# Optimization experiments

Measured on AMD Instinct MI355X. Metric: run time of the kernel, lower is better.

## Reference

```python
"""Hybrid streaming-encoder trunk: 2 layers of parallel gated token mixers + squared-ReLU MLP.

Per layer (pre-RMSNorm, plain residual adds):
  h = RMSNorm(x)
  z = h @ W_in + b_in, with columns split into
      [rglru_x | rglru_gelu_gate | conv_B | conv_C | conv_x | merge_gate_A | merge_gate_B]
  branch A (Griffin recurrent block): causal depthwise conv(width 4) -> RG-LRU (forward scan)
           -> * GeLU(gate) -> project to D_MODEL
  branch B (short gated conv): B * causal_dwconv3(C * x_c) -> project to D_MODEL
  merged = sigmoid(g_A) * A + sigmoid(g_B) * B ; x = x + merged @ W_o
  x = x + relu(RMSNorm(x) @ W_1)^2 @ W_2
final RMSNorm.

Inputs: x (BATCH, SEQ, D_MODEL) float32 plus per-layer parameters stacked on a leading DEPTH axis.
Output: (BATCH, SEQ, D_MODEL).
All mixers are strictly causal per frame, hence chunk-causal for CHUNK-sized chunks.
"""
import jax, jax.numpy as jnp
from jax import lax
import numpy as np

D_MODEL = 2048
BATCH = 4
SEQ = 4096
DEPTH = 2

D_RNN = 2048
LRU_BLOCKS = 8
LRU_BLOCK_W = D_RNN // LRU_BLOCKS
LRU_C = 8.0
CONV_A_WIDTH = 4
D_CONV = 2048
CONV_B_WIDTH = 3
D_FF = 4 * D_MODEL
EPS = 1e-6

SPLIT_SIZES = (D_RNN, D_RNN, D_CONV, D_CONV, D_CONV, D_MODEL, D_MODEL)
SPLIT_POINTS = tuple(int(v) for v in np.cumsum(SPLIT_SIZES)[:-1])
N_IN = int(sum(SPLIT_SIZES))


def _rmsnorm(x, g):
    xf = x.astype(jnp.float32)
    y = xf * lax.rsqrt(jnp.mean(xf * xf, axis=-1, keepdims=True) + EPS)
    return (y * g.astype(jnp.float32)).astype(x.dtype)


def _causal_dwconv(x, w):
    k, c = w.shape
    return lax.conv_general_dilated(
        x, w[:, None, :].astype(x.dtype), window_strides=(1,), padding=[(k - 1, 0)],
        dimension_numbers=("NWC", "WIO", "NWC"), feature_group_count=c)


def _lru_combine(left, right):
    a_l, b_l = left
    a_r, b_r = right
    return a_l * a_r, a_r * b_l + b_r


def _rg_lru(x, wr, br, wi, bi, lam):
    bsz, s, c = x.shape
    xb = x.reshape(bsz, s, LRU_BLOCKS, LRU_BLOCK_W)
    r = jax.nn.sigmoid(jnp.einsum("bsnh,nhk->bsnk", xb, wr) + br).reshape(bsz, s, c)
    i = jax.nn.sigmoid(jnp.einsum("bsnh,nhk->bsnk", xb, wi) + bi).reshape(bsz, s, c)
    log_a = -LRU_C * r.astype(jnp.float32) * jax.nn.softplus(-lam.astype(jnp.float32))
    a = jnp.exp(log_a)
    mult = jnp.sqrt(-jnp.expm1(2.0 * log_a))
    b = mult * (i * x).astype(jnp.float32)
    _, h = lax.associative_scan(_lru_combine, (a, b), axis=1)
    return h.astype(x.dtype)


def _layer(x, g1, w_in, b_in, conv_a_w, conv_a_b, lru_wr, lru_br, lru_wi, lru_bi, lru_lam,
           conv_b_w, w_pa, w_pb, w_o, g2, w_mlp1, w_mlp2):
    h = _rmsnorm(x, g1)
    z = jnp.einsum("bsd,dn->bsn", h, w_in) + b_in
    xa, ya, cb, cc, cx, ga, gb = jnp.split(z, SPLIT_POINTS, axis=-1)
    xa = _causal_dwconv(xa, conv_a_w) + conv_a_b
    xa = _rg_lru(xa, lru_wr, lru_br, lru_wi, lru_bi, lru_lam)
    out_a = jnp.einsum("bsc,cd->bsd", xa * jax.nn.gelu(ya), w_pa)
    out_b = jnp.einsum("bsc,cd->bsd", cb * _causal_dwconv(cc * cx, conv_b_w), w_pb)
    merged = jax.nn.sigmoid(ga) * out_a + jax.nn.sigmoid(gb) * out_b
    x = x + jnp.einsum("bsd,de->bse", merged, w_o)
    h2 = _rmsnorm(x, g2)
    u = jnp.square(jax.nn.relu(jnp.einsum("bsd,df->bsf", h2, w_mlp1)))
    return x + jnp.einsum("bsf,fd->bsd", u, w_mlp2)


def setup_inputs(seed: int = 0) -> dict:
    key = jax.random.key(seed)
    ks = jax.random.split(key, 24)
    f32 = jnp.float32
    L = DEPTH

    def nrm(k, shape, scale):
        return jax.random.normal(k, shape, f32) * scale

    u = jax.random.uniform(ks[10], (L, D_RNN), f32, minval=0.9, maxval=0.999)
    p = u ** (1.0 / LRU_C)
    lru_lam = jnp.log(p) - jnp.log1p(-p)
    return {
        "x": nrm(ks[0], (BATCH, SEQ, D_MODEL), 1.0),
        "norm1_g": 1.0 + nrm(ks[1], (L, D_MODEL), 0.02),
        "w_in": nrm(ks[2], (L, D_MODEL, N_IN), D_MODEL ** -0.5),
        "b_in": nrm(ks[3], (L, N_IN), 0.02),
        "conv_a_w": nrm(ks[4], (L, CONV_A_WIDTH, D_RNN), CONV_A_WIDTH ** -0.5),
        "conv_a_b": nrm(ks[5], (L, D_RNN), 0.02),
        "lru_wr": nrm(ks[6], (L, LRU_BLOCKS, LRU_BLOCK_W, LRU_BLOCK_W), LRU_BLOCK_W ** -0.5),
        "lru_br": nrm(ks[7], (L, LRU_BLOCKS, LRU_BLOCK_W), 0.02),
        "lru_wi": nrm(ks[8], (L, LRU_BLOCKS, LRU_BLOCK_W, LRU_BLOCK_W), LRU_BLOCK_W ** -0.5),
        "lru_bi": nrm(ks[9], (L, LRU_BLOCKS, LRU_BLOCK_W), 0.02),
        "lru_lam": lru_lam,
        "conv_b_w": nrm(ks[11], (L, CONV_B_WIDTH, D_CONV), CONV_B_WIDTH ** -0.5),
        "w_pa": nrm(ks[12], (L, D_RNN, D_MODEL), D_RNN ** -0.5),
        "w_pb": nrm(ks[13], (L, D_CONV, D_MODEL), D_CONV ** -0.5),
        "w_o": nrm(ks[14], (L, D_MODEL, D_MODEL), D_MODEL ** -0.5),
        "norm2_g": 1.0 + nrm(ks[15], (L, D_MODEL), 0.02),
        "w_mlp1": nrm(ks[16], (L, D_MODEL, D_FF), D_MODEL ** -0.5),
        "w_mlp2": nrm(ks[17], (L, D_FF, D_MODEL), D_FF ** -0.5),
        "final_g": 1.0 + nrm(ks[18], (D_MODEL,), 0.02),
    }


def reference(x, norm1_g, w_in, b_in, conv_a_w, conv_a_b, lru_wr, lru_br, lru_wi, lru_bi,
              lru_lam, conv_b_w, w_pa, w_pb, w_o, norm2_g, w_mlp1, w_mlp2, final_g):
    for l in range(DEPTH):
        x = _layer(x, norm1_g[l], w_in[l], b_in[l], conv_a_w[l], conv_a_b[l], lru_wr[l], lru_br[l],
                   lru_wi[l], lru_bi[l], lru_lam[l], conv_b_w[l], w_pa[l], w_pb[l], w_o[l],
                   norm2_g[l], w_mlp1[l], w_mlp2[l])
    return _rmsnorm(x, final_g)
```

## Files before the change

kernel.hip:

```cpp
#include <hip/hip_runtime.h>
#include <hip/hip_cooperative_groups.h>
#include <cstdio>
#include <cstdint>
namespace cg = cooperative_groups;

#define LAS __attribute__((address_space(3)))
typedef unsigned short bf16_t;
typedef short bf16x8 __attribute__((ext_vector_type(8)));
typedef float f32x4 __attribute__((ext_vector_type(4)));
typedef float f32x2 __attribute__((ext_vector_type(2)));
typedef unsigned u32x4 __attribute__((ext_vector_type(4)));
typedef unsigned u32x2 __attribute__((ext_vector_type(2)));

constexpr int M = 16384, D = 2048, NIN = 14336, FF = 8192, SEQ = 4096, DEPTH = 2;
constexpr float EPS = 1e-6f;
constexpr float LOG2E = 1.4426950408889634f;

constexpr size_t MiB = 1u << 20;
constexpr size_t WS_SS = 65536;
constexpr size_t WS_C8 = 1 * MiB;
constexpr size_t WS_W = 2 * MiB, LW = 146 * MiB;
constexpr size_t OW_IN = 0, OW_G = 56 * MiB, OW_PA = 58 * MiB, OW_PB = 66 * MiB, OW_O = 74 * MiB, OW_1 = 82 * MiB, OW_2 = 114 * MiB;
constexpr size_t WS_Z = 296 * MiB;
constexpr size_t SEC = (size_t)M * D;
// ... 59 lines not shown
#define XCD_BAR_WORDS 3456
#define XB_SPIN_CAP (1u << 22)
__device__ __forceinline__ unsigned xb_ld(unsigned* p)              { return __hip_atomic_load(p, __ATOMIC_RELAXED, __HIP_MEMORY_SCOPE_AGENT); }
__device__ __forceinline__ unsigned xb_add(unsigned* p, unsigned v) { return __hip_atomic_fetch_add(p, v, __ATOMIC_RELAXED, __HIP_MEMORY_SCOPE_AGENT); }
__device__ __forceinline__ unsigned xb_xcc_id() { return (unsigned)__builtin_amdgcn_s_getreg((3 << 11) | 20) & 0xFu; }
#define XB_SPIN(cond, bar) do { unsigned _sp = 0; while (cond) { __builtin_amdgcn_s_sleep(1); \
    if ((++_sp & 255u) == 0u) { if (xb_ld(&(bar)[XB_TMO])) break; if (_sp > XB_SPIN_CAP) { atomicAdd(&(bar)[XB_TMO], 1u); break; } } } } while (0)
struct XcdBarrier { unsigned* bar; unsigned x; volatile LAS unsigned* st; int wave; };
__device__ __forceinline__ XcdBarrier xcd_barrier_post(unsigned* bar, volatile LAS unsigned* st) {
    XcdBarrier b; b.bar = bar; b.x = xb_xcc_id(); b.st = st; b.wave = 0;
    return b;
}
__device__ __forceinline__ void xcd_barrier_complete(unsigned* bar, unsigned x, unsigned& nloc, unsigned& nx) {
    const unsigned G = gridDim.x * gridDim.y * gridDim.z;
    unsigned sum, cnt, mine, sp = 0u;
    for (;;) {
        sum = 0u; cnt = 0u; mine = 0u;
#pragma unroll
        for (unsigned j = 0; j < 16; ++j) { const unsigned c = xb_ld(&bar[XB_XCNT(j)]); sum += c; cnt += (c > 0u) ? 1u : 0u; mine = (j == x) ? c : mine; }
        if (sum == G) break;
        __builtin_amdgcn_s_sleep(1);
        if ((++sp & 255u) == 0u) { if (xb_ld(&bar[XB_TMO])) break; if (sp > XB_SPIN_CAP) { atomicAdd(&bar[XB_TMO], 1u); break; } }
    }
    nloc = mine > 0u ? mine : 1u; nx = cnt > 0u ? cnt : 1u;
}
__device__ __forceinline__ void xcd_barrier(const XcdBarrier& b) {
    asm volatile("s_waitcnt vmcnt(0)" ::: "memory");
    __syncthreads();
    if (b.wave == 0 && lane_id() == 0) {
        unsigned* bar = b.bar;
        __builtin_amdgcn_s_waitcnt(0);
        unsigned nloc = b.st[0], nx = b.st[1];
        if (nloc == 0u) { xcd_barrier_complete(bar, b.x, nloc, nx); b.st[0] = nloc; b.st[1] = nx; }
        const unsigned old = xb_add(&bar[XB_XSUB(b.x)], 1u);
        const unsigned gen = old / nloc;
        if (old + 1u == (gen + 1u) * nloc) {
            __builtin_amdgcn_fence(__ATOMIC_RELEASE, "agent");
            asm volatile("s_waitcnt vmcnt(0)" ::: "memory");
            const unsigned og = xb_add(&bar[XB_TOP], 1u);
            const unsigned tg = og / nx;
            if (og + 1u == (tg + 1u) * nx) xb_add(&bar[XB_TOPGEN], 1u);
            else XB_SPIN(xb_ld(&bar[XB_TOPGEN]) == tg, bar);
            __builtin_amdgcn_fence(__ATOMIC_ACQUIRE, "agent");
            xb_add(&bar[XB_XGEN(b.x)], 1u);
            asm volatile("s_waitcnt vmcnt(0)" ::: "memory");
        } else {
            XB_SPIN(xb_ld(&bar[XB_XGEN(b.x)]) == gen, bar);
            __builtin_amdgcn_fence(__ATOMIC_ACQUIRE, "agent");
            asm volatile("s_waitcnt vmcnt(0)" ::: "memory");
        }
    }
    __syncthreads();
}

#define XB_LSUB(j)  (4096 + 64 * (j))
#define XB_LGEN(j)  (5120 + 64 * (j))
__device__ __forceinline__ void xcd_local_barrier(const XcdBarrier& b) {
    asm volatile("s_waitcnt vmcnt(0)" ::: "memory");
    __syncthreads();
    if (b.wave == 0 && lane_id() == 0) {
        unsigned* bar = b.bar;
        __builtin_amdgcn_s_waitcnt(0);
        const unsigned nloc = b.st[0];
        const unsigned old = xb_add(&bar[XB_LSUB(b.x)], 1u);
        const unsigned gen = old / nloc;
        if (old + 1u == (gen + 1u) * nloc) xb_add(&bar[XB_LGEN(b.x)], 1u);
        else XB_SPIN(xb_ld(&bar[XB_LGEN(b.x)]) == gen, bar);
        __builtin_amdgcn_fence(__ATOMIC_ACQUIRE, "agent");
        asm volatile("s_waitcnt vmcnt(0)" ::: "memory");
    }
    __syncthreads();
}

namespace pg8 {
constexpr int BM = 256, BK = 64, HALF = 128, HTB = HALF * BK * 2, STAGE_BYTES = 8 * HTB, NXCD = 8, WGM = 4;
__host__ __device__ __forceinline__ int lds_byte(int r, int c) { const int st = (r >> 4) * 2 + (c >> 5), rr = r & 15, cc = c & 31, ob = rr * 64 + cc * 2; return st * 1024 + (ob ^ (((ob >> 9) & 1) << 5)); }
__host__ __device__ __forceinline__ void stage_rc(int b, int& R, int& C) { const int st = b / 1024, sb = b % 1024, swz = sb ^ (((sb >> 9) & 1) << 5); R = (st >> 1) * 16 + swz / 64; C = (st & 1) * 32 + (swz % 64) / 2; }
__host__ __device__ __forceinline__ int perm32(int rho) { const int n = rho >> 4, i = rho & 15; return 8 * (i >> 2) + 4 * n + (i & 3); }

struct Unit { int pm, pn; };
struct Gemm { const bf16_t* A; const bf16_t* Bt; int lda, K, ash, amul; const bf16_t* A2; const bf16_t* Bt2; };

struct StaticOrder {
    int nM, nN, nwg, G, c; bool revr; bool pmajor;
    __device__ void init(int M_, int N_, int G_, int c_, bool pmajor_ = false) { nM = M_ / BM; nN = N_ / BM; nwg = nM * nN; G = G_; c = c_; pmajor = pmajor_; revr = false; }
    __device__ bool next(int i, Unit& u) const {
        if ((long)i * G + c >= nwg) return false;
        const int nR = nwg / G; const int ii = (revr && nwg % G == 0) ? (nR - 1 - i) : i;
        const long L = (long)ii * G + c;
        int wgid = (int)L; { const int q = nwg / NXCD, r = nwg % NXCD, xcd = wgid % NXCD, off = wgid / NXCD; wgid = (xcd < r ? xcd * (q + 1) : r * (q + 1) + (xcd - r) * q) + off; }
        const int nig = WGM * nN, gid = wgid / nig, fm = gid * WGM, gsz = (nM - fm) < WGM ? (nM - fm) : WGM;
        const int w = wgid % nig;
        if (pmajor) { u.pn = w % nN; u.pm = fm + w / nN; } else { u.pm = fm + (w % gsz); u.pn = w / gsz; }
        return true;
    }
};

template <class Epi, int NSEG = 1>
__device__ __forceinline__ void gemm_phase(LAS unsigned char* lds, const Gemm g, const StaticOrder& S, const Epi& E, int wave_s) {
    int tid = wave_s * 64 + lane_id(); asm volatile("" : "+v"(tid));
    const int wid = __builtin_amdgcn_readfirstlane(tid >> 6), lane = tid & 63, wr = wid >> 2, wc = wid & 3, fr = lane & 15, fq = lane >> 4;
    const int K = g.K, nt = K / BK, lda = g.lda;
    unsigned voffA[2], voffB[2];
#pragma unroll
    for (int i = 0; i < 2; ++i) { int R, C; stage_rc(tid * 16 + i * 8192, R, C); const int Rb = Epi::PERM ? ((R & ~31) + perm32(R & 31)) : R;
        voffA[i] = (unsigned)(R * lda + C) * 2u; voffB[i] = (unsigned)(Rb * K + C) * 2u; }
    const size_t kstep = (size_t)(BK * 2);
    const size_t hstepA = (size_t)HALF * lda * 2, hstepB = (size_t)HALF * K * 2;
    const size_t tstepA = 2 * hstepA, tstepB = 2 * hstepB;
    const unsigned ldsw = (unsigned)wid * 1024u;
    const int aoff = lds_byte(wr * 64 + fr, fq * 8), boff = lds_byte(wc * 32 + fr, fq * 8);
#define PG8_SA(b, h) (((b) * 2 + (h)) * HTB)
#define PG8_SB(b, h) ((4 + (b) * 2 + (h)) * HTB)
#define PG8_STAGE(bufoff, gbase, voff) do { _Pragma("unroll") for (int _i = 0; _i < 2; ++_i) \
        __builtin_amdgcn_global_load_lds((const unsigned*)((const char*)(gbase) + (voff)[_i]), (LAS unsigned*)(lds + (bufoff) + ldsw + _i * 8192), 16, 0, 0); } while (0)
#define PG8_LDA(dst, b, h) do { _Pragma("unroll") for (int m = 0; m < 4; ++m) _Pragma("unroll") for (int k = 0; k < 2; ++k) dst[m][k] = *(const LAS bf16x8*)(lds + PG8_SA(b, h) + aoff + m * 2048 + k * 1024); } while (0)
#define PG8_LDB(dst, b, h) do { _Pragma("unroll") for (int n = 0; n < 2; ++n) _Pragma("unroll") for (int k = 0; k < 2; ++k) dst[n][k] = *(const LAS bf16x8*)(lds + PG8_SB(b, h) + boff + n * 2048 + k * 1024); } while (0)
#define PG8_MMA(ai, bj, At, Bt) do { __builtin_amdgcn_s_setprio(1); _Pragma("unroll") for (int m = 0; m < 4; ++m) _Pragma("unroll") for (int n = 0; n < 2; ++n) _Pragma("unroll") for (int k = 0; k < 2; ++k) \
        acc[ai][bj][m][n] = __builtin_amdgcn_mfma_f32_16x16x32_bf16(Bt[n][k], At[m][k], acc[ai][bj][m][n], 0, 0, 0); __builtin_amdgcn_s_setprio(0); } while (0)
#define PG8_WAIT_V(n) asm volatile("s_waitcnt vmcnt(" #n ")" ::: "memory")
#define PG8_WAIT_L(n) asm volatile("s_waitcnt lgkmcnt(" #n ")" ::: "memory")
#define PG8_BAR __builtin_amdgcn_s_barrier()
#define PG8_SCHED __builtin_amdgcn_sched_barrier(0)
    Unit cur, nxt; int ui = 0;
    if (!S.next(0, cur)) return;
    f32x4 acc[2][2][4][2];
#pragma unroll
    for (int a = 0; a < 2; ++a)
#pragma unroll
        for (int b = 0; b < 2; ++b)
#pragma unroll
            for (int m = 0; m < 4; ++m)
#pragma unroll
                for (int n = 0; n < 2; ++n) acc[a][b][m][n] = (f32x4){0.f, 0.f, 0.f, 0.f};
    bf16x8 At[4][2], B0[2][2], B1[2][2];
    const char* cA = (const char*)g.A + (size_t)cur.pm * tstepA + (size_t)((cur.pn >> g.ash) * g.amul) * 2; const char* cB = (const char*)g.Bt + (size_t)cur.pn * tstepB;
    PG8_STAGE(PG8_SB(0, 0), cB, voffB); PG8_STAGE(PG8_SB(0, 1), cB + hstepB, voffB); PG8_STAGE(PG8_SA(0, 0), cA, voffA); PG8_STAGE(PG8_SA(0, 1), cA + hstepA, voffA);
    if (wr == 1) PG8_BAR;
    PG8_WAIT_V(2); PG8_BAR;
    PG8_STAGE(PG8_SB(1, 0), cB + kstep, voffB); PG8_STAGE(PG8_SA(1, 0), cA + kstep, voffA); PG8_STAGE(PG8_SB(1, 1), cB + hstepB + kstep, voffB);
    PG8_WAIT_V(6); PG8_BAR;
#define PG8_KLOOP() do { \
        _Pragma("unroll 1") \
        for (int t = 0; t < nt; t += 2) { \
            const bool last = (t == nt - 2); \
            const char* a1 = cA + (size_t)(t + 1) * kstep; \
            const char* a2 = last ? nA : cA + (size_t)(t + 2) * kstep; const char* b2 = last ? nB : cB + (size_t)(t + 2) * kstep; \
            const char* a3 = a2 + kstep; const char* b3 = b2 + kstep; \
            PG8_LDB(B0, 0, 0); PG8_LDB(B1, 0, 1); PG8_SCHED; PG8_LDA(At, 0, 0); PG8_STAGE(PG8_SA(1, 1), a1 + hstepA, voffA); \
            PG8_WAIT_V(8); PG8_WAIT_L(0); PG8_BAR; PG8_MMA(0, 0, At, B0); PG8_MMA(0, 1, At, B1); PG8_BAR; PG8_SCHED; \
            PG8_LDA(At, 0, 1); PG8_STAGE(PG8_SB(0, 0), b2, voffB); PG8_STAGE(PG8_SB(0, 1), b2 + hstepB, voffB); PG8_STAGE(PG8_SA(0, 0), a2, voffA); \
            PG8_WAIT_V(8); PG8_WAIT_L(0); PG8_BAR; PG8_MMA(1, 0, At, B0); PG8_MMA(1, 1, At, B1); PG8_BAR; PG8_SCHED; \
            PG8_LDB(B0, 1, 0); PG8_LDB(B1, 1, 1); PG8_SCHED; PG8_LDA(At, 1, 0); PG8_STAGE(PG8_SA(0, 1), a2 + hstepA, voffA); \
            PG8_WAIT_V(8); PG8_WAIT_L(0); PG8_BAR; PG8_MMA(0, 0, At, B0); PG8_MMA(0, 1, At, B1); PG8_BAR; PG8_SCHED; \
            PG8_LDA(At, 1, 1); PG8_STAGE(PG8_SB(1, 0), b3, voffB); PG8_STAGE(PG8_SB(1, 1), b3 + hstepB, voffB); PG8_STAGE(PG8_SA(1, 0), a3, voffA); \
            PG8_WAIT_V(8); PG8_WAIT_L(0); PG8_BAR; PG8_MMA(1, 0, At, B0); PG8_MMA(1, 1, At, B1); PG8_BAR; PG8_SCHED; \
        } \
    } while (0)
    for (;;) {
        if constexpr (NSEG > 1) {
            const char* nA = (const char*)g.A2 + (size_t)cur.pm * tstepA + (size_t)((cur.pn >> g.ash) * g.amul) * 2; const char* nB = (const char*)g.Bt2 + (size_t)cur.pn * tstepB;
            PG8_KLOOP();
            if (wr == 0) PG8_BAR;
            E.mid(acc, cur, wr, wc, fr, fq);
            cA = nA; cB = nB;
            if (wr == 1) PG8_BAR;
        }
        const bool has_next = S.next(ui + 1, nxt);
        const char* nA = has_next ? (const char*)g.A + (size_t)nxt.pm * tstepA + (size_t)((nxt.pn >> g.ash) * g.amul) * 2 : cA; const char* nB = has_next ? (const char*)g.Bt + (size_t)nxt.pn * tstepB : cB;
        PG8_KLOOP();
        if (wr == 0) PG8_BAR;
        E(acc, cur, wr, wc, fr, fq);
        if (!has_next) break;
#pragma unroll
        for (int a = 0; a < 2; ++a)
#pragma unroll
            for (int b = 0; b < 2; ++b)
#pragma unroll
                for (int m = 0; m < 4; ++m)
#pragma unroll
                    for (int n = 0; n < 2; ++n) acc[a][b][m][n] = (f32x4){0.f, 0.f, 0.f, 0.f};
        cur = nxt; cA = nA; cB = nB; ++ui;
        if (wr == 1) PG8_BAR;
    }
    PG8_WAIT_V(0);
    PG8_BAR;
#undef PG8_KLOOP
#undef PG8_SA
#undef PG8_SB
#undef PG8_STAGE
#undef PG8_LDA
#undef PG8_LDB
#undef PG8_MMA
#undef PG8_WAIT_V
#undef PG8_WAIT_L
#undef PG8_BAR
#undef PG8_SCHED
}
}
using pg8::Unit;

typedef f32x4 AccT[2][2][4][2];

struct EpiIn {
    static constexpr bool PERM = true;
    bf16_t* Z; const float* bias; const float* ss; int stage; LAS float* rl;
    __device__ __forceinline__ void operator()(const AccT& acc, const Unit& u, int wr, int wc, int fr, int fq) const {
        const int row0 = u.pm * 256 + wr * 64 + fr;
        float rs[8]; rstd8_cached(rs, ss, (stage << 8) | u.pm, u.pm, rl, wr, wc, fr, fq);
        if (u.pn >= 24 && u.pn < 40) {
            const int ch0 = (u.pn - 24) * 128 + wc * 32 + 8 * fq;
            f32x4 bc[2], bx[2];
#pragma unroll
            for (int n = 0; n < 2; ++n) { bc[n] = *(const f32x4*)(bias + 3 * D + ch0 + 4 * n); bx[n] = *(const f32x4*)(bias + 4 * D + ch0 + 4 * n); }
            bf16_t* base = Z + 3 * SEC;
#pragma unroll
            for (int ai = 0; ai < 2; ++ai)
#pragma unroll
                for (int m = 0; m < 4; ++m) { const int row = row0 + ai * 128 + m * 16;
                    const float rstd = rs[ai * 4 + m];
                    const f32x4 v0 = (acc[ai][0][m][0] * rstd + bc[0]) * (acc[ai][1][m][0] * rstd + bx[0]), v1 = (acc[ai][0][m][1] * rstd + bc[1]) * (acc[ai][1][m][1] * rstd + bx[1]);
                    u32x4 w; w.x = cvt_pk_bf16(v0[0], v0[1]); w.y = cvt_pk_bf16(v0[2], v0[3]); w.z = cvt_pk_bf16(v1[0], v1[1]); w.w = cvt_pk_bf16(v1[2], v1[3]);
                    *(u32x4*)(base + (size_t)row * D + ch0) = w; }
            return;
        }
        if (u.pn >= 40) {
            const int ch0 = (u.pn - 40) * 128 + wc * 32 + 8 * fq;
            f32x4 ba[2], bb[2];
#pragma unroll
            for (int n = 0; n < 2; ++n) { ba[n] = *(const f32x4*)(bias + 5 * D + ch0 + 4 * n); bb[n] = *(const f32x4*)(bias + 6 * D + ch0 + 4 * n); }
#pragma unroll
            for (int ai = 0; ai < 2; ++ai)
#pragma unroll
                for (int m = 0; m < 4; ++m) { const int row = row0 + ai * 128 + m * 16;
                    const float rstd = rs[ai * 4 + m];
                    f32x4 rt[2], sb[2];
#pragma unroll
                    for (int n = 0; n < 2; ++n)
#pragma unroll
                        for (int j = 0; j < 4; ++j) { const float ea = __builtin_amdgcn_exp2f(-LOG2E * (acc[ai][0][m][n][j] * rstd + ba[n][j])), eb = __builtin_amdgcn_exp2f(-LOG2E * (acc[ai][1][m][n][j] * rstd + bb[n][j]));
                            const float pa = 1.0f + ea, pb = 1.0f + eb, q = __builtin_amdgcn_rcpf(pa * pb);
                            sb[n][j] = pa * q; rt[n][j] = pb * pb * q; }
                    u32x4 w; w.x = cvt_pk_bf16(rt[0][0], rt[0][1]); w.y = cvt_pk_bf16(rt[0][2], rt[0][3]); w.z = cvt_pk_bf16(rt[1][0], rt[1][1]); w.w = cvt_pk_bf16(rt[1][2], rt[1][3]);
                    *(u32x4*)(Z + 5 * SEC + (size_t)row * D + ch0) = w;
                    u32x4 v; v.x = cvt_pk_bf16(sb[0][0], sb[0][1]); v.y = cvt_pk_bf16(sb[0][2], sb[0][3]); v.z = cvt_pk_bf16(sb[1][0], sb[1][1]); v.w = cvt_pk_bf16(sb[1][2], sb[1][3]);
                    *(u32x4*)(Z + 6 * SEC + (size_t)row * D + ch0) = v; }
            return;
        }
        const int s = u.pn >> 3; const int colt = (u.pn & 7) * 256;
        bf16_t* base = Z + (size_t)s * SEC;
        const int col0 = colt + wc * 32 + 8 * fq, bcol0 = s * D + col0;
        f32x4 bv[2][2];
#pragma unroll
        for (int bj = 0; bj < 2; ++bj)
#pragma unroll
            for (int n = 0; n < 2; ++n) bv[bj][n] = *(const f32x4*)(bias + bcol0 + bj * 128 + 4 * n);
#pragma unroll
        for (int ai = 0; ai < 2; ++ai)
#pragma unroll
            for (int m = 0; m < 4; ++m) { bf16_t* rowp = base + (size_t)(row0 + ai * 128 + m * 16) * D + col0;
                const float rstd = rs[ai * 4 + m];
#pragma unroll
                for (int bj = 0; bj < 2; ++bj) { f32x4 v0 = acc[ai][bj][m][0] * rstd + bv[bj][0], v1 = acc[ai][bj][m][1] * rstd + bv[bj][1];
                    u32x4 w; w.x = cvt_pk_bf16(v0[0], v0[1]); w.y = cvt_pk_bf16(v0[2], v0[3]); w.z = cvt_pk_bf16(v1[0], v1[1]); w.w = cvt_pk_bf16(v1[2], v1[3]);
                    *(u32x4*)(rowp + bj * 128) = w; } }
    }
};

struct EpiGate {
    static constexpr bool PERM = true;
    const bf16_t* XC; bf16_t* LA; bf16_t* BV; const float* br; const float* bi; const float* c8p;
    __device__ __forceinline__ void operator()(const AccT& acc, const Unit& u, int wr, int wc, int fr, int fq) const {
        const int row0 = u.pm * 256 + wr * 64 + fr, ch0 = u.pn * 128 + wc * 32 + 8 * fq;
        f32x4 brv[2], biv[2], c8[2];
#pragma unroll
        for (int n = 0; n < 2; ++n) { brv[n] = *(const f32x4*)(br + ch0 + 4 * n); biv[n] = *(const f32x4*)(bi + ch0 + 4 * n); c8[n] = *(const f32x4*)(c8p + ch0 + 4 * n); }
        u32x4 xw4[8];
#pragma unroll
        for (int q = 0; q < 8; ++q) xw4[q] = *(const u32x4*)(XC + (size_t)(row0 + (q >> 2) * 128 + (q & 3) * 16) * D + ch0);
#pragma unroll
        for (int ai = 0; ai < 2; ++ai)
#pragma unroll
            for (int m = 0; m < 4; ++m) { const size_t off = (size_t)(row0 + ai * 128 + m * 16) * D + ch0;
                const u32x4 xq = xw4[ai * 4 + m];
                const float xv[8] = {bf_lo(xq.x), bf_hi(xq.x), bf_lo(xq.y), bf_hi(xq.y), bf_lo(xq.z), bf_hi(xq.z), bf_lo(xq.w), bf_hi(xq.w)};
                float lo[8], bo[8];
#pragma unroll
                for (int n = 0; n < 2; ++n)
#pragma unroll
                    for (int j = 0; j < 4; ++j) { const float er = 1.0f + __builtin_amdgcn_exp2f(-LOG2E * (acc[ai][0][m][n][j] + brv[n][j])), ei = 1.0f + __builtin_amdgcn_exp2f(-LOG2E * (acc[ai][1][m][n][j] + biv[n][j]));
                        const float qq = __builtin_amdgcn_rcpf(er * ei), r = ei * qq, ig = er * qq;
                        const float la = c8[n][j] * r; const float a2 = __builtin_amdgcn_exp2f(2.0f * la);
                        const float mult = __builtin_amdgcn_sqrtf(fmaxf(1.0f - a2, 0.0f));
                        lo[n * 4 + j] = la; bo[n * 4 + j] = mult * ig * xv[n * 4 + j]; }
                u32x4 w; w.x = cvt_pk_bf16(lo[0], lo[1]); w.y = cvt_pk_bf16(lo[2], lo[3]); w.z = cvt_pk_bf16(lo[4], lo[5]); w.w = cvt_pk_bf16(lo[6], lo[7]);
                *(u32x4*)(LA + off) = w;
                u32x4 v; v.x = cvt_pk_bf16(bo[0], bo[1]); v.y = cvt_pk_bf16(bo[2], bo[3]); v.z = cvt_pk_bf16(bo[4], bo[5]); v.w = cvt_pk_bf16(bo[6], bo[7]);
                *(u32x4*)(BV + off) = v; }
    }
};

struct EpiMerge2 {
    static constexpr bool PERM = true;
    bf16_t* RT; const bf16_t* GB;
    __device__ __forceinline__ void mid(AccT& acc, const Unit& u, int wr, int wc, int fr, int fq) const {
        const int row0 = u.pm * 256 + wr * 64 + fr, col0 = u.pn * 256 + wc * 32 + 8 * fq;
#pragma unroll
        for (int ai = 0; ai < 2; ++ai) {
            u32x4 rw[4][2];
#pragma unroll
            for (int m = 0; m < 4; ++m)
#pragma unroll
                for (int bj = 0; bj < 2; ++bj) rw[m][bj] = *(const u32x4*)(RT + (size_t)(row0 + ai * 128 + m * 16) * D + col0 + bj * 128);
#pragma unroll
            for (int m = 0; m < 4; ++m)
#pragma unroll
                for (int bj = 0; bj < 2; ++bj) { const u32x4 r = rw[m][bj];
                    acc[ai][bj][m][0] *= (f32x4){bf_lo(r.x), bf_hi(r.x), bf_lo(r.y), bf_hi(r.y)}; acc[ai][bj][m][1] *= (f32x4){bf_lo(r.z), bf_hi(r.z), bf_lo(r.w), bf_hi(r.w)}; }
        }
    }
    __device__ __forceinline__ void operator()(const AccT& acc, const Unit& u, int wr, int wc, int fr, int fq) const {
        const int row0 = u.pm * 256 + wr * 64 + fr, col0 = u.pn * 256 + wc * 32 + 8 * fq;
#pragma unroll
        for (int ai = 0; ai < 2; ++ai) {
            u32x4 gb[4][2];
#pragma unroll
            for (int m = 0; m < 4; ++m)
#pragma unroll
                for (int bj = 0; bj < 2; ++bj) gb[m][bj] = __builtin_nontemporal_load((const u32x4*)(GB + (size_t)(row0 + ai * 128 + m * 16) * D + col0 + bj * 128));
#pragma unroll
            for (int m = 0; m < 4; ++m)
#pragma unroll
                for (int bj = 0; bj < 2; ++bj) { const u32x4 b = gb[m][bj];
                    const f32x4 v0 = acc[ai][bj][m][0] * (f32x4){bf_lo(b.x), bf_hi(b.x), bf_lo(b.y), bf_hi(b.y)}, v1 = acc[ai][bj][m][1] * (f32x4){bf_lo(b.z), bf_hi(b.z), bf_lo(b.w), bf_hi(b.w)};
                    u32x4 w; w.x = cvt_pk_bf16(v0[0], v0[1]); w.y = cvt_pk_bf16(v0[2], v0[3]); w.z = cvt_pk_bf16(v1[0], v1[1]); w.w = cvt_pk_bf16(v1[2], v1[3]);
                    *(u32x4*)(RT + (size_t)(row0 + ai * 128 + m * 16) * D + col0 + bj * 128) = w; }
        }
    }
};

struct EpiResid {
    static constexpr bool PERM = true;
    const void* base; void* out; float* ss; bool base_bf16, out_f32; LAS float* red;
    __device__ __forceinline__ void operator()(const AccT& acc, const Unit& u, int wr, int wc, int fr, int fq) const {
        const int row0 = u.pm * 256 + wr * 64 + fr, col0 = u.pn * 256 + wc * 32 + 8 * fq;
#pragma unroll
        for (int ai = 0; ai < 2; ++ai) {
            f32x4 bs[4][2][2];
            if (base_bf16) {
                const bf16_t* bp = (const bf16_t*)base;
                u32x4 raw[4][2];
#pragma unroll
                for (int m = 0; m < 4; ++m)
#pragma unroll
                    for (int bj = 0; bj < 2; ++bj) raw[m][bj] = *(const u32x4*)(bp + (size_t)(row0 + ai * 128 + m * 16) * D + col0 + bj * 128);
#pragma unroll
                for (int m = 0; m < 4; ++m)
#pragma unroll
                    for (int bj = 0; bj < 2; ++bj) { const u32x4 r = raw[m][bj]; bs[m][bj][0] = (f32x4){bf_lo(r.x), bf_hi(r.x), bf_lo(r.y), bf_hi(r.y)}; bs[m][bj][1] = (f32x4){bf_lo(r.z), bf_hi(r.z), bf_lo(r.w), bf_hi(r.w)}; }
            } else {
                const float* bp = (const float*)base;
#pragma unroll
                for (int m = 0; m < 4; ++m)
#pragma unroll
                    for (int bj = 0; bj < 2; ++bj) { const size_t off = (size_t)(row0 + ai * 128 + m * 16) * D + col0 + bj * 128; bs[m][bj][0] = *(const f32x4*)(bp + off); bs[m][bj][1] = *(const f32x4*)(bp + off + 4); }
            }
#pragma unroll
            for (int m = 0; m < 4; ++m) { const int row = row0 + ai * 128 + m * 16; const size_t off = (size_t)row * D + col0; float sq = 0.f;
#pragma unroll
                for (int bj = 0; bj < 2; ++bj) {
                    const f32x4 v0 = bs[m][bj][0] + acc[ai][bj][m][0], v1 = bs[m][bj][1] + acc[ai][bj][m][1];
                    sq += (v0[0] * v0[0] + v0[1] * v0[1]) + (v0[2] * v0[2] + v0[3] * v0[3]) + (v1[0] * v1[0] + v1[1] * v1[1]) + (v1[2] * v1[2] + v1[3] * v1[3]);
                    if (out_f32) { float* op = (float*)out; *(f32x4*)(op + off + bj * 128) = v0; *(f32x4*)(op + off + bj * 128 + 4) = v1; }
                    else { u32x4 w; w.x = cvt_pk_bf16(v0[0], v0[1]); w.y = cvt_pk_bf16(v0[2], v0[3]); w.z = cvt_pk_bf16(v1[0], v1[1]); w.w = cvt_pk_bf16(v1[2], v1[3]);
                        *(u32x4*)((bf16_t*)out + off + bj * 128) = w; } }
                sq += __shfl_xor(sq, 16); sq += __shfl_xor(sq, 32);
                if (fq == 0) red[(ai * 128 + wr * 64 + m * 16 + fr) * 4 + wc] = sq; }
            asm volatile("" ::: "memory"); }
        asm volatile("s_waitcnt lgkmcnt(0)" ::: "memory"); __builtin_amdgcn_s_barrier(); asm volatile("" ::: "memory");
        { const int t = (wr * 4 + wc) * 64 + fq * 16 + fr; if (t < 256) { const f32x4 p = *(const LAS f32x4*)(red + t * 4); ss[(size_t)(u.pm * 256 + t) * 8 + u.pn] = (p.x + p.y) + (p.z + p.w); } }
    }
};

struct EpiFinal {
    static constexpr bool PERM = true;
    const bf16_t* base; float* out; float* ssp; const float* gain; LAS float* red; XcdBarrier xb; bool xlocal;
    __device__ __forceinline__ void operator()(AccT& acc, const Unit& u, int wr, int wc, int fr, int fq) const {
        const int row0 = u.pm * 256 + wr * 64 + fr, col0 = u.pn * 256 + wc * 32 + 8 * fq;
#pragma unroll
        for (int ai = 0; ai < 2; ++ai) {
            u32x4 raw[4][2];
#pragma unroll
            for (int m = 0; m < 4; ++m)
#pragma unroll
                for (int bj = 0; bj < 2; ++bj) raw[m][bj] = *(const u32x4*)(base + (size_t)(row0 + ai * 128 + m * 16) * D + col0 + bj * 128);
#pragma unroll
            for (int m = 0; m < 4; ++m) { float sq = 0.f;
#pragma unroll
                for (int bj = 0; bj < 2; ++bj) { const u32x4 r = raw[m][bj];
                    const f32x4 v0 = (f32x4){bf_lo(r.x), bf_hi(r.x), bf_lo(r.y), bf_hi(r.y)} + acc[ai][bj][m][0], v1 = (f32x4){bf_lo(r.z), bf_hi(r.z), bf_lo(r.w), bf_hi(r.w)} + acc[ai][bj][m][1];
                    acc[ai][bj][m][0] = v0; acc[ai][bj][m][1] = v1;
// ... 225 lines not shown
        }
        LOCAL_BAR();
        {
            ARGS();
            pg8::Gemm g{(const bf16_t*)(ws + WS_H), (const bf16_t*)(ws + WS_W + (size_t)l * LW + OW_G), D, 256, 1, 256, nullptr, nullptr}; pg8::StaticOrder S; S.init(M, 2 * D, G, vcu);
            EpiGate E{(const bf16_t*)(ws + WS_H), (bf16_t*)(ws + WS_Z) + 4 * SEC, (bf16_t*)(ws + WS_B), ap->in[7] + (size_t)l * D, ap->in[9] + (size_t)l * D, (const float*)(ws + WS_C8) + (size_t)l * D};
            for (int rep = 0; rep < REP_G2; ++rep) pg8::gemm_phase<EpiGate>(lds, g, S, E, wave_s);
        }
        LOCAL_BAR();
        {
            PHASE_IDS_V(); ARGS();
            const bf16_t* Zxa = (const bf16_t*)(ws + WS_Z) + 4 * SEC; const bf16_t* Bb = (const bf16_t*)(ws + WS_B); float* AggA = (float*)(ws + WS_AGG); float* AggB = AggA + 256 * D;
            for (int rep = 0; rep < REP_S1; ++rep)
            for (int item = gt; item < (M / 64) * (D / 4); item += NGT) {
                const int grp = item & 511, chunk = item >> 9, t0 = chunk * 64, c0 = grp * 4;
                f32x4 h = {0.f, 0.f, 0.f, 0.f}, P = {0.f, 0.f, 0.f, 0.f};
#pragma unroll 8
                for (int t = 0; t < 64; ++t) {
                    const size_t off = (size_t)(t0 + t) * D + c0;
                    const u32x2 lw = *(const u32x2*)(Zxa + off), bw = *(const u32x2*)(Bb + off);
                    const f32x4 la = {bf_lo(lw.x), bf_hi(lw.x), bf_lo(lw.y), bf_hi(lw.y)}, bv = {bf_lo(bw.x), bf_hi(bw.x), bf_lo(bw.y), bf_hi(bw.y)};
                    f32x4 av; av.x = __builtin_amdgcn_exp2f(la.x); av.y = __builtin_amdgcn_exp2f(la.y); av.z = __builtin_amdgcn_exp2f(la.z); av.w = __builtin_amdgcn_exp2f(la.w);
                    h = av * h + bv; P += la;
                }
                f32x4 Av; Av.x = __builtin_amdgcn_exp2f(P.x); Av.y = __builtin_amdgcn_exp2f(P.y); Av.z = __builtin_amdgcn_exp2f(P.z); Av.w = __builtin_amdgcn_exp2f(P.w);
                *(f32x4*)(AggA + (size_t)chunk * D + c0) = Av; *(f32x4*)(AggB + (size_t)chunk * D + c0) = h;
            }
        }
        GRID_BAR();
        {
            PHASE_IDS_V(); ARGS();
            const bf16_t* Zxa = (const bf16_t*)(ws + WS_Z) + 4 * SEC; const bf16_t* Bb = (const bf16_t*)(ws + WS_B); const float* AggA = (const float*)(ws + WS_AGG); const float* AggB = AggA + 256 * D;
            const bf16_t* Zgy = (const bf16_t*)(ws + WS_Z) + SEC; bf16_t* Zhy = (bf16_t*)(ws + WS_Z) + 3 * SEC;
            for (int rep = 0; rep < REP_S3; ++rep)
            for (int item = gt; item < (M / 64) * (D / 4); item += NGT) {
                const int grp = item & 511, chunk = item >> 9, t0 = chunk * 64, c0 = grp * 4;
                const int cfirst = chunk & ~63;
                f32x4 h = {0.f, 0.f, 0.f, 0.f};
#pragma unroll 1
                for (int cb8 = cfirst; cb8 < chunk; cb8 += 8) {
                    f32x4 Av[8], Bv[8];
#pragma unroll
                    for (int k = 0; k < 8; ++k) { Av[k] = *(const f32x4*)(AggA + (size_t)(cb8 + k) * D + c0); Bv[k] = *(const f32x4*)(AggB + (size_t)(cb8 + k) * D + c0); }
#pragma unroll
                    for (int k = 0; k < 8; ++k) { const bool use = (cb8 + k) < chunk; const f32x4 hn = Av[k] * h + Bv[k]; h = use ? hn : h; }
                }
#pragma unroll 1
                for (int tb = 0; tb < 64; tb += 8) {
                    u32x2 lw[8], bw[8], gv[8];
#pragma unroll
                    for (int t = 0; t < 8; ++t) { const size_t off = (size_t)(t0 + tb + t) * D + c0; lw[t] = __builtin_nontemporal_load((const u32x2*)(Zxa + off)); bw[t] = __builtin_nontemporal_load((const u32x2*)(Bb + off)); gv[t] = __builtin_nontemporal_load((const u32x2*)(Zgy + off)); }
#pragma unroll
                    for (int t = 0; t < 8; ++t) {
                        const f32x4 la = {bf_lo(lw[t].x), bf_hi(lw[t].x), bf_lo(lw[t].y), bf_hi(lw[t].y)}, bv = {bf_lo(bw[t].x), bf_hi(bw[t].x), bf_lo(bw[t].y), bf_hi(bw[t].y)};
                        const f32x4 gy = {gelu_tanh(bf_lo(gv[t].x)), gelu_tanh(bf_hi(gv[t].x)), gelu_tanh(bf_lo(gv[t].y)), gelu_tanh(bf_hi(gv[t].y))};
                        f32x4 av; av.x = __builtin_amdgcn_exp2f(la.x); av.y = __builtin_amdgcn_exp2f(la.y); av.z = __builtin_amdgcn_exp2f(la.z); av.w = __builtin_amdgcn_exp2f(la.w);
                        h = av * h + bv;
                        const f32x4 y = h * gy;
                        u32x2 o; o.x = cvt_pk_bf16(y.x, y.y); o.y = cvt_pk_bf16(y.z, y.w);
                        *(u32x2*)(Zhy + (size_t)(t0 + tb + t) * D + c0) = o;
                    }
                }
            }
        }
        LOCAL_BAR();
        {
            ARGS();
            bf16_t* Z = (bf16_t*)(ws + WS_Z);
            pg8::StaticOrder S; S.init(M, D, G, vcu);
            pg8::Gemm g{Z + 3 * SEC, (const bf16_t*)(ws + WS_W + (size_t)l * LW + OW_PA), D, D, 0, 0, Z + 2 * SEC, (const bf16_t*)(ws + WS_W + (size_t)l * LW + OW_PB)};
            EpiMerge2 E{Z + 5 * SEC, Z + 6 * SEC};
            pg8::gemm_phase<EpiMerge2, 2>(lds, g, S, E, wave_s);
        }
        LOCAL_BAR();
        {
            ARGS();
            pg8::Gemm g{(const bf16_t*)(ws + WS_Z) + 5 * SEC, (const bf16_t*)(ws + WS_W + (size_t)l * LW + OW_O), D, D, 0, 0, nullptr, nullptr}; pg8::StaticOrder S; S.init(M, D, G, vcu);
            bf16_t* R1 = (l + 1 == DEPTH) ? (bf16_t*)(ws + WS_H) : (bf16_t*)ap->out; bf16_t* R2 = (bf16_t*)ap->out + SEC;
            EpiResid E{(l == 0) ? (const void*)ap->in[0] : (const void*)R2, (void*)R1, (float*)(ws + WS_SSP) + (size_t)(2 * l + 1) * M * 8, l != 0, false, (LAS float*)(lds + 131072 + 1024)};
            pg8::gemm_phase<EpiResid>(lds, g, S, E, wave_s);
        }
        LOCAL_BAR();
        {
            ARGS();
            pg8::Gemm g{(l + 1 == DEPTH) ? (const bf16_t*)(ws + WS_H) : (const bf16_t*)ap->out, (const bf16_t*)(ws + WS_W + (size_t)l * LW + OW_1), D, D, 0, 0, nullptr, nullptr}; pg8::StaticOrder S; S.init(M, FF, G, vcu);
            EpiRelu2 E{(bf16_t*)(ws + WS_Z), (const float*)(ws + WS_SSP) + (size_t)(2 * l + 1) * M * 8, 2 * l + 2, (LAS float*)(lds + 131072 + 8192)};
            for (int rep = 0; rep < REP_G6; ++rep) pg8::gemm_phase<EpiRelu2>(lds, g, S, E, wave_s);
        }
        LOCAL_BAR();
        if (l + 1 < DEPTH) {
            ARGS();
            pg8::Gemm g{(const bf16_t*)(ws + WS_Z), (const bf16_t*)(ws + WS_W + (size_t)l * LW + OW_2), FF, FF, 0, 0, nullptr, nullptr}; pg8::StaticOrder S; S.init(M, D, G, vcu); S.revr = true;
            bf16_t* R1 = (bf16_t*)ap->out; bf16_t* R2 = R1 + SEC;
            EpiResid E{(const void*)R1, (void*)R2, (float*)(ws + WS_SSP) + (size_t)(2 * l + 2) * M * 8, true, false, (LAS float*)(lds + 131072 + 1024)};
            pg8::gemm_phase<EpiResid>(lds, g, S, E, wave_s);
            LOCAL_BAR();
        } else {
            ARGS();
            pg8::Gemm g{(const bf16_t*)(ws + WS_Z), (const bf16_t*)(ws + WS_W + (size_t)l * LW + OW_2), FF, FF, 0, 0, nullptr, nullptr}; pg8::StaticOrder S; S.init(M, D, G, vcu, true); S.revr = true;
            EpiFinal E{(const bf16_t*)(ws + WS_H), ap->out, (float*)(ws + WS_SSP) + (size_t)4 * M * 8, ap->in[18], (LAS float*)(lds + 131072 + 1024), xbar, xlocal};
            pg8::gemm_phase<EpiFinal>(lds, g, S, E, wave_s);
        }
    }
}

extern "C" void kernel_launch(void* const* d_in, const int* in_sizes, int n_in, void* d_out, int out_size, void* d_ws, size_t ws_size, hipStream_t stream) {
    static int grid = 0;
    if (grid == 0) {
        if (n_in != 19 || out_size != M * D || ws_size < WS_END) { fprintf(stderr, "kernel_launch: unexpected shapes n_in %d out %d ws %zu\n", n_in, out_size, ws_size); grid = -1; return; }
        int dev = 0, cus = 0, per_cu = 0;
        hipGetDevice(&dev); hipDeviceGetAttribute(&cus, hipDeviceAttributeMultiprocessorCount, dev);
        if (hipFuncSetAttribute((const void*)fwd_megakernel, hipFuncAttributeMaxDynamicSharedMemorySize, LDS_BYTES) != hipSuccess) { fprintf(stderr, "kernel_launch: hipFuncSetAttribute failed\n"); grid = -1; return; }
        if (hipOccupancyMaxActiveBlocksPerMultiprocessor(&per_cu, (const void*)fwd_megakernel, 512, LDS_BYTES) != hipSuccess || per_cu < 1) { fprintf(stderr, "kernel_launch: occupancy query says %d\n", per_cu); per_cu = 1; }
        (void)hipGetLastError();
        grid = cus * 1;
    }
    if (grid < 0) return;
    if (hipMemsetAsync(d_ws, 0, 65536, stream) != hipSuccess) { fprintf(stderr, "kernel_launch: memset failed\n"); return; }
    Args a{};
    for (int i = 0; i < 19; ++i) a.in[i] = (const float*)d_in[i];
    a.out = (float*)d_out; a.ws = (unsigned char*)d_ws;
    void* args[] = {&a};
    hipError_t e = hipLaunchCooperativeKernel((const void*)fwd_megakernel, dim3(grid), dim3(512), args, LDS_BYTES, stream);
    if (e != hipSuccess) fprintf(stderr, "cooperative launch failed: %s (grid %d)\n", hipGetErrorString(e), grid);
}
```

Measured before the change: 4.784 ms.

## Split MLP GEMM pair into per-XCD row-group passes for cache locality

When each XCD owns a local row range, the MLP up-projection and down-projection run in two passes, one per row-group selection (gsel), with a new static ordering that maps work units to fixed row groups per XCD. This keeps the FF intermediate for a group of rows hot in cache before the down-projection consumes it, in exchange for extra local barriers. The REP_G6 repetition loop is dropped. The change also rewrites the sigmoid gate math in two epilogues to use separate reciprocals instead of one shared reciprocal, and splits the merge mid-stage loads into smaller batches fenced by scheduling barriers to cut register pressure.

After: 4.767 ms (median of 2 runs). Within noise of the previous version (-0.4%).

```diff
diff --git a/kernel.hip b/kernel.hip
--- a/kernel.hip
+++ b/kernel.hip
@@ -165,13 +165,20 @@
 struct Gemm { const bf16_t* A; const bf16_t* Bt; int lda, K, ash, amul; const bf16_t* A2; const bf16_t* Bt2; };
 
 struct StaticOrder {
-    int nM, nN, nwg, G, c; bool revr; bool pmajor;
-    __device__ void init(int M_, int N_, int G_, int c_, bool pmajor_ = false) { nM = M_ / BM; nN = N_ / BM; nwg = nM * nN; G = G_; c = c_; pmajor = pmajor_; revr = false; }
+    int nM, nN, nwg, G, c, gsel; bool revr; bool pmajor;
+    __device__ void init(int M_, int N_, int G_, int c_, bool pmajor_ = false) { nM = M_ / BM; nN = N_ / BM; nwg = nM * nN; G = G_; c = c_; pmajor = pmajor_; revr = false; gsel = -1; }
     __device__ bool next(int i, Unit& u) const {
+        int wgid;
+        if (gsel >= 0) {
+            const int nigs = WGM * nN, off = i * (G / NXCD) + c / NXCD;
+            if (off >= nigs) return false;
+            wgid = (c % NXCD) * (nwg / NXCD) + gsel * nigs + off;
+        } else {
         if ((long)i * G + c >= nwg) return false;
         const int nR = nwg / G; const int ii = (revr && nwg % G == 0) ? (nR - 1 - i) : i;
         const long L = (long)ii * G + c;
-        int wgid = (int)L; { const int q = nwg / NXCD, r = nwg % NXCD, xcd = wgid % NXCD, off = wgid / NXCD; wgid = (xcd < r ? xcd * (q + 1) : r * (q + 1) + (xcd - r) * q) + off; }
+        wgid = (int)L; { const int q = nwg / NXCD, r = nwg % NXCD, xcd = wgid % NXCD, off = wgid / NXCD; wgid = (xcd < r ? xcd * (q + 1) : r * (q + 1) + (xcd - r) * q) + off; }
+        }
         const int nig = WGM * nN, gid = wgid / nig, fm = gid * WGM, gsz = (nM - fm) < WGM ? (nM - fm) : WGM;
         const int w = wgid % nig;
         if (pmajor) { u.pn = w % nN; u.pm = fm + w / nN; } else { u.pm = fm + (w % gsz); u.pn = w / gsz; }
@@ -322,8 +329,7 @@
                     for (int n = 0; n < 2; ++n)
 #pragma unroll
                         for (int j = 0; j < 4; ++j) { const float ea = __builtin_amdgcn_exp2f(-LOG2E * (acc[ai][0][m][n][j] * rstd + ba[n][j])), eb = __builtin_amdgcn_exp2f(-LOG2E * (acc[ai][1][m][n][j] * rstd + bb[n][j]));
-                            const float pa = 1.0f + ea, pb = 1.0f + eb, q = __builtin_amdgcn_rcpf(pa * pb);
-                            sb[n][j] = pa * q; rt[n][j] = pb * pb * q; }
+                            sb[n][j] = __builtin_amdgcn_rcpf(1.0f + eb); rt[n][j] = (1.0f + eb) * __builtin_amdgcn_rcpf(1.0f + ea); }
                     u32x4 w; w.x = cvt_pk_bf16(rt[0][0], rt[0][1]); w.y = cvt_pk_bf16(rt[0][2], rt[0][3]); w.z = cvt_pk_bf16(rt[1][0], rt[1][1]); w.w = cvt_pk_bf16(rt[1][2], rt[1][3]);
                     *(u32x4*)(Z + 5 * SEC + (size_t)row * D + ch0) = w;
                     u32x4 v; v.x = cvt_pk_bf16(sb[0][0], sb[0][1]); v.y = cvt_pk_bf16(sb[0][2], sb[0][3]); v.z = cvt_pk_bf16(sb[1][0], sb[1][1]); v.w = cvt_pk_bf16(sb[1][2], sb[1][3]);
@@ -371,8 +377,7 @@
 #pragma unroll
                 for (int n = 0; n < 2; ++n)
 #pragma unroll
-                    for (int j = 0; j < 4; ++j) { const float er = 1.0f + __builtin_amdgcn_exp2f(-LOG2E * (acc[ai][0][m][n][j] + brv[n][j])), ei = 1.0f + __builtin_amdgcn_exp2f(-LOG2E * (acc[ai][1][m][n][j] + biv[n][j]));
-                        const float qq = __builtin_amdgcn_rcpf(er * ei), r = ei * qq, ig = er * qq;
+                    for (int j = 0; j < 4; ++j) { const float r = fast_sigmoid(acc[ai][0][m][n][j] + brv[n][j]), ig = fast_sigmoid(acc[ai][1][m][n][j] + biv[n][j]);
                         const float la = c8[n][j] * r; const float a2 = __builtin_amdgcn_exp2f(2.0f * la);
                         const float mult = __builtin_amdgcn_sqrtf(fmaxf(1.0f - a2, 0.0f));
                         lo[n * 4 + j] = la; bo[n * 4 + j] = mult * ig * xv[n * 4 + j]; }
@@ -389,17 +394,18 @@
     __device__ __forceinline__ void mid(AccT& acc, const Unit& u, int wr, int wc, int fr, int fq) const {
         const int row0 = u.pm * 256 + wr * 64 + fr, col0 = u.pn * 256 + wc * 32 + 8 * fq;
 #pragma unroll
-        for (int ai = 0; ai < 2; ++ai) {
-            u32x4 rw[4][2];
-#pragma unroll
-            for (int m = 0; m < 4; ++m)
-#pragma unroll
-                for (int bj = 0; bj < 2; ++bj) rw[m][bj] = *(const u32x4*)(RT + (size_t)(row0 + ai * 128 + m * 16) * D + col0 + bj * 128);
-#pragma unroll
-            for (int m = 0; m < 4; ++m)
-#pragma unroll
-                for (int bj = 0; bj < 2; ++bj) { const u32x4 r = rw[m][bj];
+        for (int q = 0; q < 4; ++q) { const int ai = q >> 1, m0 = (q & 1) * 2;
+            u32x4 rw[2][2];
+#pragma unroll
+            for (int mm = 0; mm < 2; ++mm)
+#pragma unroll
+                for (int bj = 0; bj < 2; ++bj) rw[mm][bj] = *(const u32x4*)(RT + (size_t)(row0 + ai * 128 + (m0 + mm) * 16) * D + col0 + bj * 128);
+#pragma unroll
+            for (int mm = 0; mm < 2; ++mm)
+#pragma unroll
+                for (int bj = 0; bj < 2; ++bj) { const u32x4 r = rw[mm][bj]; const int m = m0 + mm;
                     acc[ai][bj][m][0] *= (f32x4){bf_lo(r.x), bf_hi(r.x), bf_lo(r.y), bf_hi(r.y)}; acc[ai][bj][m][1] *= (f32x4){bf_lo(r.z), bf_hi(r.z), bf_lo(r.w), bf_hi(r.w)}; }
+            asm volatile("" ::: "memory"); __builtin_amdgcn_sched_barrier(0);
         }
     }
     __device__ __forceinline__ void operator()(const AccT& acc, const Unit& u, int wr, int wc, int fr, int fq) const {
@@ -791,24 +797,32 @@
         }
         LOCAL_BAR();
         {
-            ARGS();
-            pg8::Gemm g{(l + 1 == DEPTH) ? (const bf16_t*)(ws + WS_H) : (const bf16_t*)ap->out, (const bf16_t*)(ws + WS_W + (size_t)l * LW + OW_1), D, D, 0, 0, nullptr, nullptr}; pg8::StaticOrder S; S.init(M, FF, G, vcu);
-            EpiRelu2 E{(bf16_t*)(ws + WS_Z), (const float*)(ws + WS_SSP) + (size_t)(2 * l + 1) * M * 8, 2 * l + 2, (LAS float*)(lds + 131072 + 8192)};
-            for (int rep = 0; rep < REP_G6; ++rep) pg8::gemm_phase<EpiRelu2>(lds, g, S, E, wave_s);
-        }
-        LOCAL_BAR();
-        if (l + 1 < DEPTH) {
-            ARGS();
-            pg8::Gemm g{(const bf16_t*)(ws + WS_Z), (const bf16_t*)(ws + WS_W + (size_t)l * LW + OW_2), FF, FF, 0, 0, nullptr, nullptr}; pg8::StaticOrder S; S.init(M, D, G, vcu); S.revr = true;
-            bf16_t* R1 = (bf16_t*)ap->out; bf16_t* R2 = R1 + SEC;
-            EpiResid E{(const void*)R1, (void*)R2, (float*)(ws + WS_SSP) + (size_t)(2 * l + 2) * M * 8, true, false, (LAS float*)(lds + 131072 + 1024)};
-            pg8::gemm_phase<EpiResid>(lds, g, S, E, wave_s);
-            LOCAL_BAR();
-        } else {
-            ARGS();
-            pg8::Gemm g{(const bf16_t*)(ws + WS_Z), (const bf16_t*)(ws + WS_W + (size_t)l * LW + OW_2), FF, FF, 0, 0, nullptr, nullptr}; pg8::StaticOrder S; S.init(M, D, G, vcu, true); S.revr = true;
-            EpiFinal E{(const bf16_t*)(ws + WS_H), ap->out, (float*)(ws + WS_SSP) + (size_t)4 * M * 8, ap->in[18], (LAS float*)(lds + 131072 + 1024), xbar, xlocal};
-            pg8::gemm_phase<EpiFinal>(lds, g, S, E, wave_s);
+            const bool split = xlocal && (G % 8 == 0);
+            const int ngs = split ? 8 / pg8::WGM : 1;
+            const bool lastl = (l + 1 == DEPTH);
+#pragma unroll 1
+            for (int gs = 0; gs < ngs; ++gs) {
+                {
+                    ARGS();
+                    pg8::Gemm g{lastl ? (const bf16_t*)(ws + WS_H) : (const bf16_t*)ap->out, (const bf16_t*)(ws + WS_W + (size_t)l * LW + OW_1), D, D, 0, 0, nullptr, nullptr}; pg8::StaticOrder S; S.init(M, FF, G, vcu); S.gsel = split ? gs : -1;
+                    EpiRelu2 E{(bf16_t*)(ws + WS_Z), (const float*)(ws + WS_SSP) + (size_t)(2 * l + 1) * M * 8, 2 * l + 2, (LAS float*)(lds + 131072 + 8192)};
+                    pg8::gemm_phase<EpiRelu2>(lds, g, S, E, wave_s);
+                }
+                LOCAL_BAR();
+                if (!lastl) {
+                    ARGS();
+                    pg8::Gemm g{(const bf16_t*)(ws + WS_Z), (const bf16_t*)(ws + WS_W + (size_t)l * LW + OW_2), FF, FF, 0, 0, nullptr, nullptr}; pg8::StaticOrder S; S.init(M, D, G, vcu); S.gsel = split ? gs : -1; S.revr = !split;
+                    bf16_t* R1 = (bf16_t*)ap->out; bf16_t* R2 = R1 + SEC;
+                    EpiResid E{(const void*)R1, (void*)R2, (float*)(ws + WS_SSP) + (size_t)(2 * l + 2) * M * 8, true, false, (LAS float*)(lds + 131072 + 1024)};
+                    pg8::gemm_phase<EpiResid>(lds, g, S, E, wave_s);
+                } else {
+                    ARGS();
+                    pg8::Gemm g{(const bf16_t*)(ws + WS_Z), (const bf16_t*)(ws + WS_W + (size_t)l * LW + OW_2), FF, FF, 0, 0, nullptr, nullptr}; pg8::StaticOrder S; S.init(M, D, G, vcu, true); S.gsel = split ? gs : -1; S.revr = !split;
+                    EpiFinal E{(const bf16_t*)(ws + WS_H), ap->out, (float*)(ws + WS_SSP) + (size_t)4 * M * 8, ap->in[18], (LAS float*)(lds + 131072 + 1024), xbar, xlocal};
+                    pg8::gemm_phase<EpiFinal>(lds, g, S, E, wave_s);
+                }
+            }
+            if (!lastl) LOCAL_BAR();
         }
     }
 }
```
